# Kernel tuning notes

Hardware: AMD Instinct MI355X
Metric: run time of the kernel (lower is better)

The kernel has to match this reference:

```python
import jax, jax.numpy as jnp
from jax import lax

D_MODEL = 1024
BATCH = 2
SEQ = 8192
DEPTH = 4

HEAD_DIM = 128
N_Q_HEADS = 8
N_KV_HEADS = 2
Q_PER_KV = N_Q_HEADS // N_KV_HEADS
ATTN_WIDTH = N_Q_HEADS * HEAD_DIM
KV_WIDTH = N_KV_HEADS * HEAD_DIM
WINDOW = 128
BLOCK = 128
ROPE_THETA = 10000.0

D_RNN = D_MODEL
N_RNN_BLOCKS = 8
RNN_BLOCK_W = D_RNN // N_RNN_BLOCKS
CONV_W = 4
LRU_C = 8.0

N_IN = ATTN_WIDTH + 2 * KV_WIDTH + 2 * D_RNN + 2 * D_MODEL
SPLITS = [ATTN_WIDTH,
          ATTN_WIDTH + KV_WIDTH,
          ATTN_WIDTH + 2 * KV_WIDTH,
          ATTN_WIDTH + 2 * KV_WIDTH + D_RNN,
          ATTN_WIDTH + 2 * KV_WIDTH + 2 * D_RNN,
          ATTN_WIDTH + 2 * KV_WIDTH + 2 * D_RNN + D_MODEL]

N_GROUPS = 4
EXPERTS_PER_GROUP = 8
N_EXPERTS = N_GROUPS * EXPERTS_PER_GROUP
TOP_K = 2
D_EXPERT = 512
MOE_BLOCK = 128

ALPHA = (2 * DEPTH) ** 0.25
BETA = (8 * DEPTH) ** -0.25
LN_EPS = 1e-5


def layer_norm(x, g, b):
    xf = x.astype(jnp.float32)
    mu = xf.mean(-1, keepdims=True)
    var = jnp.square(xf - mu).mean(-1, keepdims=True)
    y = (xf - mu) * lax.rsqrt(var + LN_EPS) * g.astype(jnp.float32) + b.astype(jnp.float32)
    return y.astype(x.dtype)


def rope(t):
    S = t.shape[1]
    inv = ROPE_THETA ** (-jnp.arange(0, HEAD_DIM, 2, dtype=jnp.float32) / HEAD_DIM)
    ang = jnp.arange(S, dtype=jnp.float32)[:, None] * inv[None, :]
    cos = jnp.cos(ang)[None, :, None, :]
    sin = jnp.sin(ang)[None, :, None, :]
    tf = t.astype(jnp.float32)
    t1, t2 = tf[..., : HEAD_DIM // 2], tf[..., HEAD_DIM // 2:]
    return jnp.concatenate([t1 * cos - t2 * sin, t2 * cos + t1 * sin], axis=-1).astype(t.dtype)


def window_attention(q, k, v, sink):
    B, S = q.shape[0], q.shape[1]
    nb = S // BLOCK
    qb = q.reshape(B, nb, BLOCK, N_KV_HEADS, Q_PER_KV, HEAD_DIM)

    def neighbours(t):
        tp = jnp.pad(t, ((0, 0), (BLOCK, BLOCK), (0, 0), (0, 0)))
        tp = tp.reshape(B, nb + 2, BLOCK, N_KV_HEADS, HEAD_DIM)
        return jnp.concatenate([tp[:, :-2], tp[:, 1:-1], tp[:, 2:]], axis=2)

    kw, vw = neighbours(k), neighbours(v)
    s = jnp.einsum('bnqhgd,bnkhd->bnhgqk', qb, kw,
                   preferred_element_type=jnp.float32) * (HEAD_DIM ** -0.5)
    qi = jnp.arange(BLOCK)[:, None]
    kj = jnp.arange(3 * BLOCK)[None, :]
    rel = kj - BLOCK - qi
    kpos = jnp.arange(nb)[:, None, None] * BLOCK + kj[None] - BLOCK
    mask = (jnp.abs(rel) <= WINDOW)[None] & (kpos >= 0) & (kpos < S)
    s = jnp.where(mask[None, :, None, None], s, -1e30)
    sk = sink.astype(jnp.float32).reshape(1, 1, N_KV_HEADS, Q_PER_KV, 1, 1)
    m = jnp.maximum(s.max(-1, keepdims=True), sk)
    p = jnp.exp(s - m)
    denom = p.sum(-1, keepdims=True) + jnp.exp(sk - m)
    p = (p / denom).astype(v.dtype)
    o = jnp.einsum('bnhgqk,bnkhd->bnqhgd', p, vw)
    return o.reshape(B, S, ATTN_WIDTH)


def centred_conv(x, w, b):
    S = x.shape[1]
    left = CONV_W // 2
    xp = jnp.pad(x, ((0, 0), (left, CONV_W - 1 - left), (0, 0)))
    y = xp[:, 0:S] * w[0]
    for tap in range(1, CONV_W):
        y = y + xp[:, tap:tap + S] * w[tap]
    return y + b


def block_diag(x, w, b):
    B, S = x.shape[0], x.shape[1]
    y = jnp.einsum('bsnc,ncd->bsnd', x.reshape(B, S, N_RNN_BLOCKS, RNN_BLOCK_W), w)
    return y.reshape(B, S, D_RNN) + b


def linear_scan(a, u):
    def comb(left, right):
        a1, b1 = left
        a2, b2 = right
        return a1 * a2, a2 * b1 + b2
    _, h = lax.associative_scan(comb, (a, u), axis=1)
    return h


def rg_lru(xc, w_r, b_r, w_i, b_i, lam, reverse):
    r = jax.nn.sigmoid(block_diag(xc, w_r, b_r).astype(jnp.float32))
    i = jax.nn.sigmoid(block_diag(xc, w_i, b_i).astype(jnp.float32))
    log_a = -LRU_C * r * jax.nn.softplus(-lam.astype(jnp.float32))
    a = jnp.exp(log_a)
    mult = jnp.sqrt(-jnp.expm1(2.0 * log_a))
    u = xc.astype(jnp.float32) * i * mult
    if reverse:
        h = jnp.flip(linear_scan(jnp.flip(a, 1), jnp.flip(u, 1)), 1)
    else:
        h = linear_scan(a, u)
    return h


def mixer(x, w_in, w_sink, w_conv, b_conv, w_rec_gate, b_rec_gate, w_in_gate, b_in_gate,
          lru_lambda, w_attn_o, w_rnn_o, w_out):
    B, S = x.shape[0], x.shape[1]
    z = x @ w_in
    q, k, v, xr, yr, ga, gr = jnp.split(z, SPLITS, axis=-1)
    q = rope(q.reshape(B, S, N_Q_HEADS, HEAD_DIM))
    k = rope(k.reshape(B, S, N_KV_HEADS, HEAD_DIM))
    v = v.reshape(B, S, N_KV_HEADS, HEAD_DIM)
    y_attn = window_attention(q, k, v, w_sink) @ w_attn_o

    xc = centred_conv(xr, w_conv, b_conv)
    h = (rg_lru(xc, w_rec_gate[0], b_rec_gate[0], w_in_gate[0], b_in_gate[0], lru_lambda[0], False)
         + rg_lru(xc, w_rec_gate[1], b_rec_gate[1], w_in_gate[1], b_in_gate[1], lru_lambda[1], True))
    y_rnn = (h.astype(x.dtype) * jax.nn.gelu(yr, approximate=True)) @ w_rnn_o

    merged = jax.nn.sigmoid(ga) * y_attn + jax.nn.sigmoid(gr) * y_rnn
    return merged @ w_out


def hier_moe(x, w_rg, b_rg, w_re, b_re, w_g, w_u, w_d):
    B, S, D = x.shape
    T = B * S
    xt = x.reshape(T, D)
    g_prob = jax.nn.softmax((xt @ w_rg + b_rg).astype(jnp.float32), axis=-1)
    g_val, g_idx = lax.top_k(g_prob, 1)
    e_logits = (xt @ w_re + b_re).astype(jnp.float32).reshape(T, N_GROUPS, EXPERTS_PER_GROUP)
    e_in_group = jnp.take_along_axis(e_logits, g_idx[:, :, None], axis=1)[:, 0]
    top_l, top_i = lax.top_k(e_in_group, TOP_K)
    gate = jax.nn.softmax(top_l, axis=-1) * g_val

    eid = (g_idx * EXPERTS_PER_GROUP + top_i).reshape(-1)
    tok = jnp.repeat(jnp.arange(T, dtype=jnp.int32), TOP_K)
    wt = gate.reshape(-1).astype(x.dtype)
    n_assign = T * TOP_K
    order = jnp.argsort(eid)
    se = eid[order]
    counts = jnp.bincount(eid, length=N_EXPERTS)
    starts = jnp.cumsum(counts) - counts
    pcounts = (counts + MOE_BLOCK - 1) // MOE_BLOCK * MOE_BLOCK
    pends = jnp.cumsum(pcounts)
    pstarts = pends - pcounts
    dest = pstarts[se] + jnp.arange(n_assign, dtype=jnp.int32) - starts[se]
    n_blocks = -(-n_assign // MOE_BLOCK) + N_EXPERTS
    n_rows = n_blocks * MOE_BLOCK
    buf_tok = jnp.full((n_rows,), T, jnp.int32).at[dest].set(tok[order])
    buf_w = jnp.zeros((n_rows,), x.dtype).at[dest].set(wt[order])
    block_e = jnp.minimum(jnp.searchsorted(pends, jnp.arange(n_blocks) * MOE_BLOCK, side='right'),
                          N_EXPERTS - 1)
    x_pad = jnp.concatenate([xt, jnp.zeros((1, D), xt.dtype)], axis=0)
    xb = x_pad[buf_tok].reshape(n_blocks, MOE_BLOCK, D)

    def expert_block(args):
        xblk, e = args
        hid = jax.nn.silu(xblk @ w_g[e]) * (xblk @ w_u[e])
        return hid @ w_d[e]

    yb = lax.map(expert_block, (xb, block_e)).reshape(n_rows, D) * buf_w[:, None]
    out = jnp.zeros((T + 1, D), x.dtype).at[buf_tok].add(yb)[:T]
    return out.reshape(B, S, D)


def setup_inputs(seed: int = 0) -> dict:
    key = jax.random.key(seed)
    ks = jax.random.split(key, 24)
    f32 = jnp.float32

    def nrm(k, shape, scale):
        return jax.random.normal(k, shape, f32) * scale

    x = nrm(ks[0], (BATCH, SEQ, D_MODEL), 1.0)
    col_scale = jnp.concatenate([jnp.ones((ATTN_WIDTH + KV_WIDTH,), f32),
                                 jnp.full((KV_WIDTH,), BETA, f32),
                                 jnp.ones((2 * D_RNN + 2 * D_MODEL,), f32)])
    w_in = nrm(ks[1], (DEPTH, D_MODEL, N_IN), D_MODEL ** -0.5) * col_scale
    w_sink = nrm(ks[2], (DEPTH, N_Q_HEADS), 0.5)
    w_conv = nrm(ks[3], (DEPTH, CONV_W, D_RNN), CONV_W ** -0.5)
    b_conv = nrm(ks[4], (DEPTH, D_RNN), 0.02)
    w_rec_gate = nrm(ks[5], (DEPTH, 2, N_RNN_BLOCKS, RNN_BLOCK_W, RNN_BLOCK_W), RNN_BLOCK_W ** -0.5)
    b_rec_gate = nrm(ks[6], (DEPTH, 2, D_RNN), 0.02)
    w_in_gate = nrm(ks[7], (DEPTH, 2, N_RNN_BLOCKS, RNN_BLOCK_W, RNN_BLOCK_W), RNN_BLOCK_W ** -0.5)
    b_in_gate = nrm(ks[8], (DEPTH, 2, D_RNN), 0.02)
    u = jax.random.uniform(ks[9], (DEPTH, 2, D_RNN), f32, 0.9, 0.999)
    s = u ** (1.0 / LRU_C)
    lru_lambda = jnp.log(s) - jnp.log1p(-s)
    w_attn_o = nrm(ks[10], (DEPTH, ATTN_WIDTH, D_MODEL), ATTN_WIDTH ** -0.5 * BETA)
    w_rnn_o = nrm(ks[11], (DEPTH, D_RNN, D_MODEL), D_RNN ** -0.5 * BETA)
    w_out = nrm(ks[12], (DEPTH, D_MODEL, D_MODEL), D_MODEL ** -0.5 * BETA)
    ln_g = 1.0 + nrm(ks[13], (DEPTH, 2, D_MODEL), 0.02)
    ln_b = nrm(ks[14], (DEPTH, 2, D_MODEL), 0.02)
    w_router_group = nrm(ks[15], (DEPTH, D_MODEL, N_GROUPS), D_MODEL ** -0.5)
    b_router_group = nrm(ks[16], (DEPTH, N_GROUPS), 0.01)
    w_router_expert = nrm(ks[17], (DEPTH, D_MODEL, N_EXPERTS), D_MODEL ** -0.5)
    b_router_expert = nrm(ks[18], (DEPTH, N_EXPERTS), 0.01)
    w_exp_gate = nrm(ks[19], (DEPTH, N_EXPERTS, D_MODEL, D_EXPERT), D_MODEL ** -0.5)
    w_exp_up = nrm(ks[20], (DEPTH, N_EXPERTS, D_MODEL, D_EXPERT), D_MODEL ** -0.5 * BETA)
    w_exp_down = nrm(ks[21], (DEPTH, N_EXPERTS, D_EXPERT, D_MODEL), D_EXPERT ** -0.5 * BETA)
    return {"x": x, "w_in": w_in, "w_sink": w_sink, "w_conv": w_conv, "b_conv": b_conv,
            "w_rec_gate": w_rec_gate, "b_rec_gate": b_rec_gate,
            "w_in_gate": w_in_gate, "b_in_gate": b_in_gate, "lru_lambda": lru_lambda,
            "w_attn_o": w_attn_o, "w_rnn_o": w_rnn_o, "w_out": w_out,
            "ln_g": ln_g, "ln_b": ln_b,
            "w_router_group": w_router_group, "b_router_group": b_router_group,
            "w_router_expert": w_router_expert, "b_router_expert": b_router_expert,
            "w_exp_gate": w_exp_gate, "w_exp_up": w_exp_up, "w_exp_down": w_exp_down}


def reference(x, w_in, w_sink, w_conv, b_conv, w_rec_gate, b_rec_gate, w_in_gate, b_in_gate,
              lru_lambda, w_attn_o, w_rnn_o, w_out, ln_g, ln_b,
              w_router_group, b_router_group, w_router_expert, b_router_expert,
              w_exp_gate, w_exp_up, w_exp_down):
    for l in range(DEPTH):
        mix = mixer(x, w_in[l], w_sink[l], w_conv[l], b_conv[l], w_rec_gate[l], b_rec_gate[l],
                    w_in_gate[l], b_in_gate[l], lru_lambda[l], w_attn_o[l], w_rnn_o[l], w_out[l])
        x = layer_norm(ALPHA * x + mix, ln_g[l, 0], ln_b[l, 0])
        ffn = hier_moe(x, w_router_group[l], b_router_group[l], w_router_expert[l], b_router_expert[l],
                       w_exp_gate[l], w_exp_up[l], w_exp_down[l])
        x = layer_norm(ALPHA * x + ffn, ln_g[l, 1], ln_b[l, 1])
    return x
```

## Files before the change

### kernel.hip

```cpp
#include <hip/hip_runtime.h>
#include <hip/hip_bf16.h>
#include <cstdio>
#include <cstdint>

#ifndef MK_ONE_LAUNCH
#define MK_ONE_LAUNCH 1
#endif
#ifndef EN_ATTN
#define EN_ATTN 1
#endif
#ifndef EN_RNN
#define EN_RNN 1
#endif
#ifndef EN_MOE
#define EN_MOE 1
#endif

constexpr int DM = 1024, NBATCH = 2, SEQ = 8192, TOK = NBATCH * SEQ, DEPTH = 4;
constexpr int HD = 128, NQH = 8, NKVH = 2, KVW = NKVH * HD, WIN = 128;
constexpr int NIN = 5632;
constexpr int NEXP = 32, DEXP = 512, MOE_ROWS_MAX = 40960, MOE_TILES_MAX = 160;
constexpr float ALPHA = 1.6817928305074292f;
constexpr float LN_EPS = 1e-5f;
constexpr int CHUNK = 128, NCHUNK = SEQ / CHUNK;
// ... 481 lines not shown
    TOut* Ow = cur.O + (size_t)(wid * QBLK) * OS;
#pragma unroll
    for (int r = 0; r < 16; ++r) { const int orow = crow(r, hi);
#pragma unroll
        for (int d0 = 0; d0 < 4; ++d0) { const float v = o[d0][r] * rli[r];
            if constexpr (same_t<TOut, float>::v) { Ow[(size_t)orow * OS + d0 * 32 + r32] = v; }
            else { const float vn = __shfl_xor(v, 1);
                   if ((r32 & 1) == 0) *(unsigned*)(Ow + (size_t)orow * OS + d0 * 32 + r32) = cvtpk(v, vn); } } }
    if constexpr (F32) {
#pragma unroll
        for (int d0 = 0; d0 < 8; ++d0) S.qr[d0] = pack8(S.tq[2 * d0], S.tq[2 * d0 + 1]); }
    __syncthreads();
#undef RESC
#undef KBASE
#undef ACT
#undef MASKT
#undef SEAM_K0
#undef HALF_STEP
}
#undef ROW
#undef VMW
#undef VMWN
#undef SLOAD_H
#undef SWRITE_HK
#undef SWRITE_HV
#undef SWRITE_H
#undef SLOAD_F
#undef SWRITE_KF
#undef SWRITE_VF


}
#undef KSWZ
#undef SBAR

constexpr int NWAVES = 8, NTHREADS = NWAVES * 64;
constexpr size_t MiB = 1u << 20;
constexpr size_t WS_CTL = 0, CTL_ZERO_BYTES = 1 * MiB;
constexpr size_t WS_WIN = 2 * MiB;
constexpr size_t WS_WAO = 46 * MiB, WS_WRO = 54 * MiB, WS_WOUT = 62 * MiB;
constexpr size_t WS_WG = 70 * MiB;
constexpr size_t WS_WR = 74 * MiB;
constexpr size_t WS_RCOS = 75 * MiB, WS_RSIN = 77 * MiB;
constexpr size_t WS_SP = 79 * MiB;
constexpr size_t WS_ROUTE = 80 * MiB;
constexpr size_t WS_SUMM = 82 * MiB;
constexpr size_t WS_WGU = 96 * MiB;
constexpr size_t WS_WD = 352 * MiB;
constexpr size_t WS_XB = 480 * MiB;
constexpr size_t WS_X1 = 512 * MiB;
constexpr size_t WS_XRES = 576 * MiB;
constexpr size_t WS_Q = 640 * MiB, WS_K = 672 * MiB, WS_V = 680 * MiB, WS_XR = 688 * MiB, WS_YG = 720 * MiB, WS_GA = 752 * MiB, WS_GR = 784 * MiB;
constexpr size_t WS_AO = 816 * MiB, WS_HG = 848 * MiB, WS_YA = 880 * MiB, WS_MG = 912 * MiB, WS_END = 944 * MiB;
constexpr size_t WS_XS = 640 * MiB;
constexpr size_t WS_HID = 720 * MiB;
constexpr size_t WS_YB = 760 * MiB;
constexpr size_t RT_TOKE = 0, RT_TOKPOS = 131072, RT_TOKW = 262144, RT_SLOT = 393216, RT_ROWW = 557056, RT_TILEE = 720896, RT_BLKCNT = 786432;
constexpr int CW_BAR = 4096;
constexpr int CW_CNT = 16384;

constexpr int LDS_BYTES = 147456;

#define GAS __attribute__((address_space(1)))
#define LAS __attribute__((address_space(3)))
typedef unsigned short bf16raw;
typedef unsigned v4u __attribute__((ext_vector_type(4)));
typedef unsigned v2u __attribute__((ext_vector_type(2)));
typedef float f32x4 __attribute__((ext_vector_type(4)));
typedef float f32x2 __attribute__((ext_vector_type(2)));
typedef short bf16x8 __attribute__((ext_vector_type(8)));
#define LDS_WAIT() asm volatile("s_waitcnt lgkmcnt(0)" ::: "memory")
__device__ __forceinline__ unsigned f2bf(float f) { unsigned u = __builtin_bit_cast(unsigned, f); return (u + 0x7fffu + ((u >> 16) & 1u)) >> 16; }
__device__ __forceinline__ unsigned pk2(float lo, float hi) { return f2bf(lo) | (f2bf(hi) << 16); }
__device__ __forceinline__ float bflo(unsigned w) { return __builtin_bit_cast(float, w << 16); }
__device__ __forceinline__ float bfhi(unsigned w) { return __builtin_bit_cast(float, w & 0xffff0000u); }
__device__ __forceinline__ float wave_sum(float v) {
#pragma unroll
    for (int o = 1; o < 64; o <<= 1) v += __shfl_xor(v, o);
    return v;
}

#define XB_TMO      128
#define XB_XCNT(j)  (256  + 64 * (j))
#define XB_XSUB(j)  (1280 + 64 * (j))
#define XB_XGEN(j)  (2304 + 64 * (j))
#define XB_TOP      3328
#define XB_TOPGEN   3392
#define XCD_BAR_WORDS 3456
#define XB_SPIN_CAP (1u << 18)

__device__ __forceinline__ unsigned xb_ld(unsigned* p)              { return __hip_atomic_load(p, __ATOMIC_RELAXED, __HIP_MEMORY_SCOPE_AGENT); }
__device__ __forceinline__ unsigned xb_add(unsigned* p, unsigned v) { return __hip_atomic_fetch_add(p, v, __ATOMIC_RELAXED, __HIP_MEMORY_SCOPE_AGENT); }
__device__ __forceinline__ unsigned xb_xcc_id() { return (unsigned)__builtin_amdgcn_s_getreg((3 << 11) | 20) & 0xFu; }
#define XB_SPIN(cond, bar) do { unsigned _sp = 0; while (cond) { __builtin_amdgcn_s_sleep(1); \
    if ((++_sp & 255u) == 0u) { if (xb_ld(&(bar)[XB_TMO])) break; if (_sp > XB_SPIN_CAP) { atomicAdd(&(bar)[XB_TMO], 1u); break; } } } } while (0)

struct XcdBarrier {
    unsigned* bar; unsigned x;
    volatile LAS unsigned* st;
};

__device__ __forceinline__ XcdBarrier xcd_barrier_post(unsigned* bar, volatile LAS unsigned* st) {
    XcdBarrier b; b.bar = bar; b.x = xb_xcc_id(); b.st = st;
    if (threadIdx.x == 0) (void)xb_add(&bar[XB_XCNT(b.x)], 1u);
    return b;
}
__device__ __forceinline__ void xcd_barrier_complete(unsigned* bar, unsigned x, unsigned& nloc, unsigned& nx) {
    const unsigned G = gridDim.x * gridDim.y * gridDim.z;
    unsigned sum, cnt, mine, sp = 0u;
    for (;;) {
        sum = 0u; cnt = 0u; mine = 0u;
#pragma unroll
        for (unsigned j = 0; j < 16; ++j) { const unsigned c = xb_ld(&bar[XB_XCNT(j)]); sum += c; cnt += (c > 0u) ? 1u : 0u; mine = (j == x) ? c : mine; }
        if (sum == G) break;
        __builtin_amdgcn_s_sleep(1);
        if ((++sp & 255u) == 0u) { if (xb_ld(&bar[XB_TMO])) break; if (sp > XB_SPIN_CAP) { atomicAdd(&bar[XB_TMO], 1u); break; } }
    }
    nloc = mine > 0u ? mine : 1u; nx = cnt > 0u ? cnt : 1u;
}

__device__ __forceinline__ void xcd_barrier(const XcdBarrier& b) {
    asm volatile("s_waitcnt vmcnt(0)" ::: "memory");
    __syncthreads();
    if (threadIdx.x == 0) {
        unsigned* bar = b.bar;
        __builtin_amdgcn_s_waitcnt(0);
        unsigned nloc = b.st[0], nx = b.st[1];
        if (nloc == 0u) { xcd_barrier_complete(bar, b.x, nloc, nx); b.st[0] = nloc; b.st[1] = nx; }
        const unsigned old = xb_add(&bar[XB_XSUB(b.x)], 1u);
        const unsigned gen = old / nloc;
        if (old + 1u == (gen + 1u) * nloc) {
            __builtin_amdgcn_fence(__ATOMIC_RELEASE, "agent");
            asm volatile("s_waitcnt vmcnt(0)" ::: "memory");
            const unsigned og = xb_add(&bar[XB_TOP], 1u);
            const unsigned tg = og / nx;
            if (og + 1u == (tg + 1u) * nx) xb_add(&bar[XB_TOPGEN], 1u);
            else XB_SPIN(xb_ld(&bar[XB_TOPGEN]) == tg, bar);
            __builtin_amdgcn_fence(__ATOMIC_ACQUIRE, "agent");
            xb_add(&bar[XB_XGEN(b.x)], 1u);
            asm volatile("s_waitcnt vmcnt(0)" ::: "memory");
        } else {
            XB_SPIN(xb_ld(&bar[XB_XGEN(b.x)]) == gen, bar);
            __builtin_amdgcn_fence(__ATOMIC_ACQUIRE, "agent");
            asm volatile("s_waitcnt vmcnt(0)" ::: "memory");
        }
    }
    __syncthreads();
}
template <int MAP> __device__ __forceinline__ int dest_row(int n, int aux) {
    if (MAP == 1) { if (n >= 1280) return n; const int hb = n & ~127, d = n & 127, dd = d & 63; return hb + 32 * (dd >> 4) + 8 * ((dd >> 2) & 3) + 4 * (d >> 6) + (dd & 3); }
    if (MAP == 2) return 256 * (n >> 7) + 128 * aux + (n & 127);
    return n;
}
template <int MAP> __device__ __forceinline__ void p0_transpose_item(const float* W, int K, int N, bf16raw* WT, int aux, LAS float* scr, int item, int lane) {
    const int nblk = N / 32, kb = item / nblk, nb = item % nblk, k0 = 64 * kb, n0 = 32 * nb;
    float t[32];
#pragma unroll
    for (int i = 0; i < 32; ++i) { const int kk = 2 * i + (lane >> 5); t[i] = __builtin_nontemporal_load(W + (size_t)(k0 + kk) * N + n0 + (lane & 31)); }
#pragma unroll
    for (int i = 0; i < 32; ++i) { const int kk = 2 * i + (lane >> 5); scr[kk * 33 + (lane & 31)] = t[i]; }
    LDS_WAIT(); asm volatile("" ::: "memory");
    const int c = lane & 7;
#pragma unroll
    for (int j = 0; j < 4; ++j) { const int n = (lane >> 3) + 8 * j; const LAS float* s = scr + (8 * c) * 33 + n;
        v4u o; o.x = pk2(s[0 * 33], s[1 * 33]); o.y = pk2(s[2 * 33], s[3 * 33]); o.z = pk2(s[4 * 33], s[5 * 33]); o.w = pk2(s[6 * 33], s[7 * 33]);
        *(v4u*)(WT + (size_t)dest_row<MAP>(n0 + n, aux) * K + k0 + 8 * c) = o; }
    LDS_WAIT(); asm volatile("" ::: "memory");
}
struct Ptrs {
    const float* in[22]; float* out; unsigned char* ws;
};
__device__ __forceinline__ void p0_prologue(const Ptrs& P, LAS unsigned char* lds, int vcu, int G, int wave, int lane) {
    LAS float* scr = (LAS float*)(lds + wave * 16384);
    const int gw = vcu * NWAVES + wave, NGW = G * NWAVES;
    bf16raw* WIN = (bf16raw*)(P.ws + WS_WIN); bf16raw* WAO = (bf16raw*)(P.ws + WS_WAO); bf16raw* WRO = (bf16raw*)(P.ws + WS_WRO); bf16raw* WOUT = (bf16raw*)(P.ws + WS_WOUT);
    bf16raw* WG = (bf16raw*)(P.ws + WS_WG); bf16raw* WGU = (bf16raw*)(P.ws + WS_WGU); bf16raw* WD = (bf16raw*)(P.ws + WS_WD);
    constexpr int I_IN = 16 * (NIN / 32);
    constexpr int I_SQ = 16 * 32;
    constexpr int I_G = 2 * 4;
    constexpr int I_E = 16 * 16;
    constexpr int N_IN = DEPTH * I_IN, N_SQ = DEPTH * I_SQ, N_G = DEPTH * 16 * I_G, N_E = DEPTH * NEXP * I_E;
    constexpr int NITEMS = N_IN + 3 * N_SQ + 2 * N_G + 3 * N_E;
    for (int it = gw; it < NITEMS; it += NGW) {
        int r = it;
        if (r < N_IN) { const int l = r / I_IN; p0_transpose_item<1>(P.in[1] + (size_t)l * DM * NIN, DM, NIN, WIN + (size_t)l * NIN * DM, 0, scr, r % I_IN, lane); continue; } r -= N_IN;
        if (r < N_SQ) { const int l = r / I_SQ; p0_transpose_item<0>(P.in[10] + (size_t)l * DM * DM, DM, DM, WAO + (size_t)l * DM * DM, 0, scr, r % I_SQ, lane); continue; } r -= N_SQ;
        if (r < N_SQ) { const int l = r / I_SQ; p0_transpose_item<0>(P.in[11] + (size_t)l * DM * DM, DM, DM, WRO + (size_t)l * DM * DM, 0, scr, r % I_SQ, lane); continue; } r -= N_SQ;
        if (r < N_SQ) { const int l = r / I_SQ; p0_transpose_item<0>(P.in[12] + (size_t)l * DM * DM, DM, DM, WOUT + (size_t)l * DM * DM, 0, scr, r % I_SQ, lane); continue; } r -= N_SQ;
        if (r < 2 * N_G) { const int gate = r / N_G; r -= gate * N_G; const int mat = r / I_G;
            const int l = mat >> 4, dir = (mat >> 3) & 1, n = mat & 7;
            p0_transpose_item<0>(P.in[gate ? 7 : 5] + (size_t)mat * 16384, 128, 128, WG + ((size_t)((l * 2 + dir) * 2 + gate) * 8 + n) * 16384, 0, scr, r % I_G, lane); continue; } r -= 2 * N_G;
        if (r < 2 * N_E) { const int s = r / N_E; r -= s * N_E; const int le = r / I_E;
            p0_transpose_item<2>(P.in[s ? 20 : 19] + (size_t)le * DM * DEXP, DM, DEXP, WGU + (size_t)le * 1024 * DM, s, scr, r % I_E, lane); continue; } r -= 2 * N_E;
        { const int le = r / I_E; p0_transpose_item<0>(P.in[21] + (size_t)le * DEXP * DM, DEXP, DM, WD + (size_t)le * DM * DEXP, 0, scr, r % I_E, lane); }
    }
    const int gt = gw * 64 + lane, NGT = NGW * 64;
    float* rc = (float*)(P.ws + WS_RCOS); float* rs = (float*)(P.ws + WS_RSIN);
    for (int i = gt; i < SEQ * 64; i += NGT) { const int t = i >> 6, f = i & 63;
        const float inv = (float)pow(10000.0, -(double)f / 64.0); const float ang = (float)t * inv;
        rc[i] = (float)cos((double)ang); rs[i] = (float)sin((double)ang); }
    float* sp = (float*)(P.ws + WS_SP);
    for (int i = gt; i < DEPTH * 2 * 1024; i += NGT) { const double lam = (double)P.in[9][i]; sp[i] = (float)(8.0 * log1p(exp(-lam))); }
    float* wr = (float*)(P.ws + WS_WR);
    for (int i = gt; i < DEPTH * 36 * 1024; i += NGT) { const int l = i / (36 * 1024), o = (i / 1024) % 36, k = i & 1023;
        wr[i] = o < 4 ? P.in[15][((size_t)l * 1024 + k) * 4 + o] : P.in[17][((size_t)l * 1024 + k) * 32 + (o - 4)]; }
    bf16raw* XB = (bf16raw*)(P.ws + WS_XB);
    for (int i = gt; i < TOK * DM / 8; i += NGT) { const f32x4 a = *(const f32x4*)(P.in[0] + (size_t)i * 8), b = *(const f32x4*)(P.in[0] + (size_t)i * 8 + 4);
        v4u o; o.x = pk2(a[0], a[1]); o.y = pk2(a[2], a[3]); o.z = pk2(b[0], b[1]); o.w = pk2(b[2], b[3]); *(v4u*)(XB + (size_t)i * 8) = o; }
}

constexpr int XC_LD = 272;
constexpr int SCAN_XC = 0, SCAN_OUT = 128 * XC_LD, OUT_LD = 528;
typedef float f32x4s __attribute__((ext_vector_type(4)));
template <bool PASS2>
__device__ __forceinline__ void scan_unit(const Ptrs& P, LAS unsigned char* lds, int l, int b, int ch, int n, int tid, int wave, int lane) {
    const bf16raw* XR = (const bf16raw*)(P.ws + WS_XR);
    const int t0 = ch * CHUNK;
    const int col = lane & 15, q = lane >> 4, dcol = 16 * wave + col, gc = n * 128 + dcol;
    const f32x2* SUMM = (const f32x2*)(P.ws + WS_SUMM);
    f32x2 sm[2][16];
    if (PASS2) {
#pragma unroll
        for (int dir = 0; dir < 2; ++dir) {
            const int nlist = dir == 0 ? ch : (NCHUNK - 1 - ch), lo = (q * nlist) >> 2, hi = ((q + 1) * nlist) >> 2;
#pragma unroll
            for (int i = 0; i < 16; ++i) { const int idx = lo + i; const int ic = idx < NCHUNK ? idx : NCHUNK - 1; const int c2 = dir == 0 ? ic : (NCHUNK - 1 - ic);
                const f32x2 s = SUMM[((size_t)((b * 2 + dir) * NCHUNK + c2)) * 1024 + gc];
                sm[dir][i] = idx < hi ? s : (f32x2){1.f, 0.f}; }
        }
    }
    {
        const int cg = tid & 15, tl = tid >> 4, c0 = n * 128 + cg * 8;
        float xv[7][8];
#pragma unroll
        for (int i = 0; i < 7; ++i) { const int t = t0 + 4 * tl - 2 + i; const int tc = t < 0 ? 0 : (t >= SEQ ? SEQ - 1 : t);
            v4u raw = *(const v4u*)(XR + ((size_t)(b * SEQ + tc)) * 1024 + c0);
            if (t != tc) raw = (v4u){0u, 0u, 0u, 0u};
            xv[i][0] = bflo(raw.x); xv[i][1] = bfhi(raw.x); xv[i][2] = bflo(raw.y); xv[i][3] = bfhi(raw.y); xv[i][4] = bflo(raw.z); xv[i][5] = bfhi(raw.z); xv[i][6] = bflo(raw.w); xv[i][7] = bfhi(raw.w); }
        const float* wc = P.in[3] + (size_t)l * 4 * 1024 + c0; const float* bc = P.in[4] + (size_t)l * 1024 + c0;
        float w[4][8], bb[8];
#pragma unroll
        for (int tap = 0; tap < 4; ++tap) { const f32x4 a = *(const f32x4*)(wc + tap * 1024), c = *(const f32x4*)(wc + tap * 1024 + 4);
            w[tap][0] = a[0]; w[tap][1] = a[1]; w[tap][2] = a[2]; w[tap][3] = a[3]; w[tap][4] = c[0]; w[tap][5] = c[1]; w[tap][6] = c[2]; w[tap][7] = c[3]; }
        { const f32x4 a = *(const f32x4*)bc, c = *(const f32x4*)(bc + 4); bb[0] = a[0]; bb[1] = a[1]; bb[2] = a[2]; bb[3] = a[3]; bb[4] = c[0]; bb[5] = c[1]; bb[6] = c[2]; bb[7] = c[3]; }
#pragma unroll
        for (int j = 0; j < 4; ++j) { float o[8];
#pragma unroll
            for (int e = 0; e < 8; ++e) o[e] = bb[e] + w[0][e] * xv[j][e] + w[1][e] * xv[j + 1][e] + w[2][e] * xv[j + 2][e] + w[3][e] * xv[j + 3][e];
            v4u pk; pk.x = pk2(o[0], o[1]); pk.y = pk2(o[2], o[3]); pk.z = pk2(o[4], o[5]); pk.w = pk2(o[6], o[7]);
            *(LAS v4u*)(lds + SCAN_XC + (4 * tl + j) * XC_LD + cg * 16) = pk; }
    }
    __syncthreads();
    const bf16raw* WG = (const bf16raw*)(P.ws + WS_WG);
    bf16x8 Bf[2][2][4];
    float br[2], bi[2], spv[2];
#pragma unroll
    for (int dir = 0; dir < 2; ++dir) {
#pragma unroll
        for (int gate = 0; gate < 2; ++gate)
#pragma unroll
            for (int ks = 0; ks < 4; ++ks) Bf[dir][gate][ks] = *(const bf16x8*)(WG + (((size_t)((l * 2 + dir) * 2 + gate) * 8 + n) * 128 + dcol) * 128 + 32 * ks + 8 * q);
        br[dir] = P.in[6][(size_t)(l * 2 + dir) * 1024 + gc]; bi[dir] = P.in[8][(size_t)(l * 2 + dir) * 1024 + gc]; spv[dir] = ((const float*)(P.ws + WS_SP))[(size_t)(l * 2 + dir) * 1024 + gc] * 1.4426950408889634f;
    }
#pragma unroll
    for (int dir = 0; dir < 2; ++dir) {
        float carry = 0.f, atot = 1.f;
        if (PASS2) {
            float A = 1.f, H = 0.f;
#pragma unroll
            for (int i = 0; i < 16; ++i) { H = sm[dir][i].x * H + sm[dir][i].y; A = A * sm[dir][i].x; }
#pragma unroll
            for (int k = 0; k < 4; ++k) { const float Ak = __shfl(A, col + 16 * k), Hk = __shfl(H, col + 16 * k); carry = Ak * carry + Hk; }
        }
#pragma unroll 1
        for (int half = 0; half < 2; ++half) {
            float Pc[4][4], Sc[4][4], Pa[4], Sa[4];
#pragma unroll
            for (int i = 0; i < 4; ++i) {
                const int kk = half * 4 + i, kb = dir == 0 ? kk : 7 - kk;
                f32x4s accr = {0.f, 0.f, 0.f, 0.f}, acci = {0.f, 0.f, 0.f, 0.f};
#pragma unroll
                for (int ks = 0; ks < 4; ++ks) { const bf16x8 a = *(const LAS bf16x8*)(lds + SCAN_XC + (16 * kb + col) * XC_LD + (32 * ks + 8 * q) * 2);
                    accr = __builtin_amdgcn_mfma_f32_16x16x32_bf16(a, Bf[dir][0][ks], accr, 0, 0, 0);
                    acci = __builtin_amdgcn_mfma_f32_16x16x32_bf16(a, Bf[dir][1][ks], acci, 0, 0, 0); }
                float av[4], uv[4];
#pragma unroll
                for (int j = 0; j < 4; ++j) {
                    const unsigned short xraw = *(const LAS unsigned short*)(lds + SCAN_XC + (16 * kb + 4 * q + j) * XC_LD + dcol * 2);
                    const float xc = __builtin_bit_cast(float, (unsigned)xraw << 16);
                    const float r = pg8::sigmoid_f(accr[j] + br[dir]), ig = pg8::sigmoid_f(acci[j] + bi[dir]);
                    const float la2 = -r * spv[dir];
                    av[j] = __builtin_amdgcn_exp2f(la2);
                    uv[j] = xc * ig * __builtin_amdgcn_sqrtf(__builtin_fmaf(-av[j], av[j], 1.f));
                }
                if (dir == 0) { Pc[i][0] = av[0]; Sc[i][0] = uv[0];
#pragma unroll
                    for (int j = 1; j < 4; ++j) { Pc[i][j] = Pc[i][j - 1] * av[j]; Sc[i][j] = av[j] * Sc[i][j - 1] + uv[j]; } }
                else { Pc[i][3] = av[3]; Sc[i][3] = uv[3];
#pragma unroll
                    for (int j = 2; j >= 0; --j) { Pc[i][j] = Pc[i][j + 1] * av[j]; Sc[i][j] = av[j] * Sc[i][j + 1] + uv[j]; } }
                Pa[i] = dir == 0 ? Pc[i][3] : Pc[i][0]; Sa[i] = dir == 0 ? Sc[i][3] : Sc[i][0];
            }
            float Ak[4][4], Hk[4][4];
#pragma unroll
            for (int i = 0; i < 4; ++i)
#pragma unroll
                for (int k = 0; k < 4; ++k) { const int qq = dir == 0 ? k : 3 - k; Ak[i][k] = __shfl(Pa[i], col + 16 * qq); Hk[i][k] = __shfl(Sa[i], col + 16 * qq); }
            float hs[4];
#pragma unroll
            for (int i = 0; i < 4; ++i) { float run = carry; hs[i] = carry;
#pragma unroll
                for (int k = 0; k < 4; ++k) { const int qq = dir == 0 ? k : 3 - k; if (qq == q) hs[i] = run; run = Ak[i][k] * run + Hk[i][k]; atot *= Ak[i][k]; }
                carry = run; }
            if (PASS2) {
#pragma unroll
                for (int i = 0; i < 4; ++i) { const int kk = half * 4 + i, kb = dir == 0 ? kk : 7 - kk;
#pragma unroll
                    for (int j = 0; j < 4; ++j) { const float h = Sc[i][j] + Pc[i][j] * hs[i];
                        LAS float* op = (LAS float*)(lds + SCAN_OUT + (16 * kb + 4 * q + j) * OUT_LD + dcol * 4);
                        if (dir == 0) *op = h; else *op = *op + h; } }
            }
        }
        if (!PASS2) { if (q == 0) ((f32x2*)(P.ws + WS_SUMM))[((size_t)((b * 2 + dir) * NCHUNK + ch)) * 1024 + gc] = (f32x2){atot, carry}; }
    }
    if (PASS2) {
        __syncthreads();
        const bf16raw* YG = (const bf16raw*)(P.ws + WS_YG); bf16raw* HG = (bf16raw*)(P.ws + WS_HG);
        const int cg = tid & 15, tl = tid >> 4, c0 = n * 128 + cg * 8;
#pragma unroll
        for (int j = 0; j < 4; ++j) { const int t = t0 + 4 * tl + j; const size_t go = ((size_t)(b * SEQ + t)) * 1024 + c0;
            const f32x4 h0 = *(const LAS f32x4*)(lds + SCAN_OUT + (4 * tl + j) * OUT_LD + cg * 32), h1 = *(const LAS f32x4*)(lds + SCAN_OUT + (4 * tl + j) * OUT_LD + cg * 32 + 16); const v4u yv = *(const v4u*)(YG + go);
            v4u o; o.x = pk2(h0[0] * bflo(yv.x), h0[1] * bfhi(yv.x)); o.y = pk2(h0[2] * bflo(yv.y), h0[3] * bfhi(yv.y));
            o.z = pk2(h1[0] * bflo(yv.z), h1[1] * bfhi(yv.z)); o.w = pk2(h1[2] * bflo(yv.w), h1[3] * bfhi(yv.w));
            *(v4u*)(HG + go) = o; }
    }
    __syncthreads();
}

__device__ __forceinline__ void ln1_router_phase(const Ptrs& P, LAS unsigned char* lds, int l, int vcu, int G, int tid, int wave, int lane) {
    float* X1 = (float*)(P.ws + WS_X1); bf16raw* XB = (bf16raw*)(P.ws + WS_XB);
    const float* gam = P.in[13] + (size_t)(l * 2 + 0) * 1024; const float* bet = P.in[14] + (size_t)(l * 2 + 0) * 1024;
    const float* WR = (const float*)(P.ws + WS_WR) + (size_t)l * 36 * 1024;
    LAS int* lcnt = (LAS int*)lds;
    if (tid < NEXP) lcnt[tid] = 0;
    __syncthreads();
    int* tok_e = (int*)(P.ws + WS_ROUTE + RT_TOKE); int* tok_pos = (int*)(P.ws + WS_ROUTE + RT_TOKPOS); float* tok_w = (float*)(P.ws + WS_ROUTE + RT_TOKW);
    f32x4 gv[4], bv[4];
#pragma unroll
    for (int j = 0; j < 4; ++j) { gv[j] = *(const f32x4*)(gam + 4 * lane + 256 * j); bv[j] = *(const f32x4*)(bet + 4 * lane + 256 * j); }
    const float mybias = lane < 4 ? P.in[16][l * 4 + lane] : (lane < 36 ? P.in[18][l * 32 + lane - 4] : 0.f);
    for (int it = 0; it < 2; ++it) { const int m0 = vcu * 64 + wave * 8 + it * 4;
        f32x4 x[4][4]; float lg[4];
#pragma unroll
        for (int r = 0; r < 4; ++r) {
            float* row = X1 + (size_t)(m0 + r) * 1024; float s = 0.f;
#pragma unroll
            for (int j = 0; j < 4; ++j) { x[r][j] = *(const f32x4*)(row + 4 * lane + 256 * j); s += (x[r][j][0] + x[r][j][1]) + (x[r][j][2] + x[r][j][3]); }
            const float mean = wave_sum(s) * (1.f / 1024.f); float s2 = 0.f;
#pragma unroll
            for (int j = 0; j < 4; ++j) { x[r][j] = x[r][j] - mean; s2 += (x[r][j][0] * x[r][j][0] + x[r][j][1] * x[r][j][1]) + (x[r][j][2] * x[r][j][2] + x[r][j][3] * x[r][j][3]); }
            const float rstd = 1.f / sqrtf(wave_sum(s2) * (1.f / 1024.f) + LN_EPS);
#pragma unroll
            for (int j = 0; j < 4; ++j) { x[r][j] = x[r][j] * rstd * gv[j] + bv[j];
                *(f32x4*)(row + 4 * lane + 256 * j) = x[r][j];
                v2u o; o.x = pk2(x[r][j][0], x[r][j][1]); o.y = pk2(x[r][j][2], x[r][j][3]);
                *(v2u*)(XB + (size_t)(m0 + r) * 1024 + 4 * lane + 256 * j) = o; }
            lg[r] = 0.f;
        }
        for (int o = 0; o < 36; ++o) {
            f32x4 w[4];
#pragma unroll
            for (int j = 0; j < 4; ++j) w[j] = *(const f32x4*)(WR + (size_t)o * 1024 + 4 * lane + 256 * j);
#pragma unroll
            for (int r = 0; r < 4; ++r) { float p = 0.f;
#pragma unroll
                for (int j = 0; j < 4; ++j) p += (x[r][j][0] * w[j][0] + x[r][j][1] * w[j][1]) + (x[r][j][2] * w[j][2] + x[r][j][3] * w[j][3]);
                p = wave_sum(p); if (lane == o) lg[r] = p; }
        }
#pragma unroll
        for (int r = 0; r < 4; ++r) {
            const float v = lg[r] + mybias;
            float g[4];
#pragma unroll
            for (int k = 0; k < 4; ++k) g[k] = __shfl(v, k);
            int gi = 0; float gm = g[0];
#pragma unroll
            for (int k = 1; k < 4; ++k) if (g[k] > gm) { gm = g[k]; gi = k; }
            float den = 0.f;
#pragma unroll
            for (int k = 0; k < 4; ++k) den += expf(g[k] - gm);
            const float gval = 1.f / den;
            float e[8];
#pragma unroll
            for (int k = 0; k < 8; ++k) e[k] = __shfl(v, 4 + 8 * gi + k);
            int i1 = 0; float v1 = e[0];
#pragma unroll
            for (int k = 1; k < 8; ++k) if (e[k] > v1) { v1 = e[k]; i1 = k; }
            int i2 = -1; float v2 = 0.f;
#pragma unroll
            for (int k = 0; k < 8; ++k) if (k != i1 && (i2 < 0 || e[k] > v2)) { v2 = e[k]; i2 = k; }
            const float ex = expf(v2 - v1), w1 = gval / (1.f + ex), w2 = gval * ex / (1.f + ex);
            if (lane == 0) { const int m = m0 + r, e1 = gi * 8 + i1, e2 = gi * 8 + i2;
                const int p1 = __hip_atomic_fetch_add(lcnt + e1, 1, __ATOMIC_RELAXED, __HIP_MEMORY_SCOPE_WORKGROUP), p2 = __hip_atomic_fetch_add(lcnt + e2, 1, __ATOMIC_RELAXED, __HIP_MEMORY_SCOPE_WORKGROUP);
                tok_e[2 * m] = e1; tok_pos[2 * m] = p1; tok_w[2 * m] = w1; tok_e[2 * m + 1] = e2; tok_pos[2 * m + 1] = p2; tok_w[2 * m + 1] = w2; }
        }
    }
    __syncthreads();
    if (tid < NEXP) ((int*)(P.ws + WS_ROUTE + RT_BLKCNT))[vcu * NEXP + tid] = lcnt[tid];
    __syncthreads();
}
__device__ __forceinline__ void gather_phase(const Ptrs& P, LAS unsigned char* lds, int l, int vcu, int G, int tid, int wave, int lane) {
    LAS int* ps = (LAS int*)lds;
    const int* blkcnt = (const int*)(P.ws + WS_ROUTE + RT_BLKCNT);
    { const int e = tid & 31, part = tid >> 5; int tot = 0, pre = 0;
#pragma unroll
        for (int i = 0; i < 16; ++i) { const int b2 = part * 16 + i; const int c = blkcnt[b2 * NEXP + e]; tot += c; pre += b2 < vcu ? c : 0; }
        ps[256 + part * 32 + e] = tot; ps[768 + part * 32 + e] = pre; }
    __syncthreads();
    if (tid < NEXP) { int tot = 0, pre = 0;
#pragma unroll
        for (int p2 = 0; p2 < 16; ++p2) { tot += ps[256 + p2 * 32 + tid]; pre += ps[768 + p2 * 32 + tid]; }
        ps[64 + tid] = tot; ps[128 + tid] = pre; }
    __syncthreads();
    if (tid == 0) { int acc = 0; for (int e = 0; e < NEXP; ++e) { ps[e] = acc; acc += (ps[64 + e] + 255) & ~255; } ps[32] = acc; }
    __syncthreads();
    const int* tok_e = (const int*)(P.ws + WS_ROUTE + RT_TOKE); const int* tok_pos = (const int*)(P.ws + WS_ROUTE + RT_TOKPOS); const float* tok_w = (const float*)(P.ws + WS_ROUTE + RT_TOKW);
    int* slot = (int*)(P.ws + WS_ROUTE + RT_SLOT); float* roww = (float*)(P.ws + WS_ROUTE + RT_ROWW); int* tile_e = (int*)(P.ws + WS_ROUTE + RT_TILEE);
    const bf16raw* XB = (const bf16raw*)(P.ws + WS_XB); bf16raw* XS = (bf16raw*)(P.ws + WS_XS);
    for (int i = 0; i < 16; ++i) { const int a = vcu * 128 + wave * 16 + i;
        const int e = tok_e[a], dest = ps[e] + ps[128 + e] + tok_pos[a];
        const v4u* src = (const v4u*)(XB + (size_t)(a >> 1) * 1024); v4u* dst = (v4u*)(XS + (size_t)dest * 1024);
        const v4u a0 = src[lane], a1 = src[64 + lane]; dst[lane] = a0; dst[64 + lane] = a1;
        if (lane == 0) { slot[dest] = a; roww[dest] = tok_w[a]; }
    }
    const int total = ps[32];
    for (int r = (vcu * NTHREADS + tid); r < total; r += G * NTHREADS) {
        int e = 0;
#pragma unroll 1
        for (int k = 1; k < NEXP; ++k) if (r >= ps[k]) e = k;
        if (r - ps[e] >= ps[64 + e]) { slot[r] = -1; roww[r] = 0.f; }
    }
    if (vcu == 0) {
        const int nt = total >> 8;
        for (int t = tid; t < nt; t += NTHREADS) { int e = 0;
#pragma unroll 1
            for (int k = 1; k < NEXP; ++k) if (t * 256 >= ps[k]) e = k;
            tile_e[t] = e; }
        if (tid == 0) tile_e[MOE_TILES_MAX] = nt;
    }
    __syncthreads();
}
__device__ __forceinline__ void ln2_phase(const Ptrs& P, int l, float* dstf, bool use_moe, int vcu, int G, int wave, int lane) {
    const float* X1 = (const float*)(P.ws + WS_X1); bf16raw* XB = (bf16raw*)(P.ws + WS_XB); const bf16raw* YB = (const bf16raw*)(P.ws + WS_YB);
    const float* gam = P.in[13] + (size_t)(l * 2 + 1) * 1024; const float* bet = P.in[14] + (size_t)(l * 2 + 1) * 1024;
    const int gw = vcu * NWAVES + wave, NGW = G * NWAVES;
    f32x4 gv[4], bv[4];
#pragma unroll
    for (int j = 0; j < 4; ++j) { gv[j] = *(const f32x4*)(gam + 4 * lane + 256 * j); bv[j] = *(const f32x4*)(bet + 4 * lane + 256 * j); }
    for (int m = gw; m < TOK; m += NGW) {
        f32x4 x[4]; float s = 0.f;
#pragma unroll
        for (int j = 0; j < 4; ++j) { x[j] = *(const f32x4*)(X1 + (size_t)m * 1024 + 4 * lane + 256 * j) * ALPHA;
            if (use_moe) { const v2u y0 = *(const v2u*)(YB + (size_t)(2 * m) * 1024 + 4 * lane + 256 * j), y1 = *(const v2u*)(YB + (size_t)(2 * m + 1) * 1024 + 4 * lane + 256 * j);
                x[j][0] += bflo(y0.x) + bflo(y1.x); x[j][1] += bfhi(y0.x) + bfhi(y1.x); x[j][2] += bflo(y0.y) + bflo(y1.y); x[j][3] += bfhi(y0.y) + bfhi(y1.y); }
            s += (x[j][0] + x[j][1]) + (x[j][2] + x[j][3]); }
        const float mean = wave_sum(s) * (1.f / 1024.f); float s2 = 0.f;
#pragma unroll
        for (int j = 0; j < 4; ++j) { x[j] = x[j] - mean; s2 += (x[j][0] * x[j][0] + x[j][1] * x[j][1]) + (x[j][2] * x[j][2] + x[j][3] * x[j][3]); }
        const float rstd = 1.f / sqrtf(wave_sum(s2) * (1.f / 1024.f) + LN_EPS);
#pragma unroll
        for (int j = 0; j < 4; ++j) { x[j] = x[j] * rstd * gv[j] + bv[j];
            *(f32x4*)(dstf + (size_t)m * 1024 + 4 * lane + 256 * j) = x[j];
            v2u o; o.x = pk2(x[j][0], x[j][1]); o.y = pk2(x[j][2], x[j][3]);
// ... 170 lines not shown
```

Measured before the change: 3.866 ms.

## Restructure RG-LRU chunk scan: swizzled LDS, per-lane 16-step scans, prescaled gate weights

The gate weights and biases are prescaled by -log2(e) at transpose and load time, so each sigmoid becomes exp2 followed by rcp and the bias is folded into the MFMA accumulator init. The LDS layout for the conv output gets an XOR-style chunk swizzle to cut bank conflicts on the MFMA A-operand reads. Rows are remapped so each lane owns 16 consecutive timesteps, which allows a serial 16-step scan per lane with only one shuffle-combine round per half instead of four. The x values are pulled out through an extra MFMA against a one-hot selector matrix instead of scalar LDS loads. The cost is an extra MFMA, more live registers and more index arithmetic.

After: 3.828 ms. Within noise of the previous version (-1.0%).

```diff
diff --git a/kernel.hip b/kernel.hip
--- a/kernel.hip
+++ b/kernel.hip
@@ -657,13 +657,13 @@
     if (MAP == 2) return 256 * (n >> 7) + 128 * aux + (n & 127);
     return n;
 }
-template <int MAP> __device__ __forceinline__ void p0_transpose_item(const float* W, int K, int N, bf16raw* WT, int aux, LAS float* scr, int item, int lane) {
+template <int MAP> __device__ __forceinline__ void p0_transpose_item(const float* W, int K, int N, bf16raw* WT, int aux, LAS float* scr, int item, int lane, float scale = 1.f) {
     const int nblk = N / 32, kb = item / nblk, nb = item % nblk, k0 = 64 * kb, n0 = 32 * nb;
     float t[32];
 #pragma unroll
     for (int i = 0; i < 32; ++i) { const int kk = 2 * i + (lane >> 5); t[i] = __builtin_nontemporal_load(W + (size_t)(k0 + kk) * N + n0 + (lane & 31)); }
 #pragma unroll
-    for (int i = 0; i < 32; ++i) { const int kk = 2 * i + (lane >> 5); scr[kk * 33 + (lane & 31)] = t[i]; }
+    for (int i = 0; i < 32; ++i) { const int kk = 2 * i + (lane >> 5); scr[kk * 33 + (lane & 31)] = t[i] * scale; }
     LDS_WAIT(); asm volatile("" ::: "memory");
     const int c = lane & 7;
 #pragma unroll
@@ -694,7 +694,7 @@
         if (r < N_SQ) { const int l = r / I_SQ; p0_transpose_item<0>(P.in[12] + (size_t)l * DM * DM, DM, DM, WOUT + (size_t)l * DM * DM, 0, scr, r % I_SQ, lane); continue; } r -= N_SQ;
         if (r < 2 * N_G) { const int gate = r / N_G; r -= gate * N_G; const int mat = r / I_G;
             const int l = mat >> 4, dir = (mat >> 3) & 1, n = mat & 7;
-            p0_transpose_item<0>(P.in[gate ? 7 : 5] + (size_t)mat * 16384, 128, 128, WG + ((size_t)((l * 2 + dir) * 2 + gate) * 8 + n) * 16384, 0, scr, r % I_G, lane); continue; } r -= 2 * N_G;
+            p0_transpose_item<0>(P.in[gate ? 7 : 5] + (size_t)mat * 16384, 128, 128, WG + ((size_t)((l * 2 + dir) * 2 + gate) * 8 + n) * 16384, 0, scr, r % I_G, lane, -1.4426950408889634f); continue; }     r -= 2 * N_G;
         if (r < 2 * N_E) { const int s = r / N_E; r -= s * N_E; const int le = r / I_E;
             p0_transpose_item<2>(P.in[s ? 20 : 19] + (size_t)le * DM * DEXP, DM, DEXP, WGU + (size_t)le * 1024 * DM, s, scr, r % I_E, lane); continue; } r -= 2 * N_E;
         { const int le = r / I_E; p0_transpose_item<0>(P.in[21] + (size_t)le * DEXP * DM, DEXP, DM, WD + (size_t)le * DM * DEXP, 0, scr, r % I_E, lane); }
@@ -717,6 +717,7 @@
 constexpr int XC_LD = 272;
 constexpr int SCAN_XC = 0, SCAN_OUT = 128 * XC_LD, OUT_LD = 528;
 typedef float f32x4s __attribute__((ext_vector_type(4)));
+__device__ __forceinline__ int xc_off(int row, int chunk) { return row * XC_LD + (((chunk + 4 * (row >> 4)) & 15) << 4); }
 template <bool PASS2>
 __device__ __forceinline__ void scan_unit(const Ptrs& P, LAS unsigned char* lds, int l, int b, int ch, int n, int tid, int wave, int lane) {
     const bf16raw* XR = (const bf16raw*)(P.ws + WS_XR);
@@ -753,20 +754,27 @@
 #pragma unroll
             for (int e = 0; e < 8; ++e) o[e] = bb[e] + w[0][e] * xv[j][e] + w[1][e] * xv[j + 1][e] + w[2][e] * xv[j + 2][e] + w[3][e] * xv[j + 3][e];
             v4u pk; pk.x = pk2(o[0], o[1]); pk.y = pk2(o[2], o[3]); pk.z = pk2(o[4], o[5]); pk.w = pk2(o[6], o[7]);
-            *(LAS v4u*)(lds + SCAN_XC + (4 * tl + j) * XC_LD + cg * 16) = pk; }
+            *(LAS v4u*)(lds + SCAN_XC + xc_off(4 * tl + j, cg)) = pk; }
     }
     __syncthreads();
     const bf16raw* WG = (const bf16raw*)(P.ws + WS_WG);
     bf16x8 Bf[2][2][4];
-    float br[2], bi[2], spv[2];
+    float br[2], bi[2], nsp2[2];
 #pragma unroll
     for (int dir = 0; dir < 2; ++dir) {
 #pragma unroll
         for (int gate = 0; gate < 2; ++gate)
 #pragma unroll
             for (int ks = 0; ks < 4; ++ks) Bf[dir][gate][ks] = *(const bf16x8*)(WG + (((size_t)((l * 2 + dir) * 2 + gate) * 8 + n) * 128 + dcol) * 128 + 32 * ks + 8 * q);
-        br[dir] = P.in[6][(size_t)(l * 2 + dir) * 1024 + gc]; bi[dir] = P.in[8][(size_t)(l * 2 + dir) * 1024 + gc]; spv[dir] = ((const float*)(P.ws + WS_SP))[(size_t)(l * 2 + dir) * 1024 + gc] * 1.4426950408889634f;
-    }
+        br[dir] = -1.4426950408889634f * P.in[6][(size_t)(l * 2 + dir) * 1024 + gc]; bi[dir] = -1.4426950408889634f * P.in[8][(size_t)(l * 2 + dir) * 1024 + gc];
+        nsp2[dir] = -1.4426950408889634f * ((const float*)(P.ws + WS_SP))[(size_t)(l * 2 + dir) * 1024 + gc];
+    }
+    bf16x8 Bsel;
+    { const int jt = 16 * (wave & 1) + col - 8 * q; v4u w;
+      w.x = (jt == 0 ? 0x3F80u : 0u) | (jt == 1 ? 0x3F800000u : 0u); w.y = (jt == 2 ? 0x3F80u : 0u) | (jt == 3 ? 0x3F800000u : 0u);
+      w.z = (jt == 4 ? 0x3F80u : 0u) | (jt == 5 ? 0x3F800000u : 0u); w.w = (jt == 6 ? 0x3F80u : 0u) | (jt == 7 ? 0x3F800000u : 0u);
+      Bsel = __builtin_bit_cast(bf16x8, w); }
+    const int wsel = wave >> 1;
 #pragma unroll
     for (int dir = 0; dir < 2; ++dir) {
         float carry = 0.f, atot = 1.f;
@@ -778,52 +786,50 @@
             for (int k = 0; k < 4; ++k) { const float Ak = __shfl(A, col + 16 * k), Hk = __shfl(H, col + 16 * k); carry = Ak * carry + Hk; }
         }
 #pragma unroll 1
-        for (int half = 0; half < 2; ++half) {
-            float Pc[4][4], Sc[4][4], Pa[4], Sa[4];
+        for (int hh = 0; hh < 2; ++hh) {
+            const int tb = 64 * (dir == 0 ? hh : 1 - hh);
+            float e1[16], e2[16], xq[16];
 #pragma unroll
             for (int i = 0; i < 4; ++i) {
-                const int kk = half * 4 + i, kb = dir == 0 ? kk : 7 - kk;
-                f32x4s accr = {0.f, 0.f, 0.f, 0.f}, acci = {0.f, 0.f, 0.f, 0.f};
-#pragma unroll
-                for (int ks = 0; ks < 4; ++ks) { const bf16x8 a = *(const LAS bf16x8*)(lds + SCAN_XC + (16 * kb + col) * XC_LD + (32 * ks + 8 * q) * 2);
+                const int row = tb + 16 * (col >> 2) + 4 * i + (col & 3);
+                f32x4s accr = {br[dir], br[dir], br[dir], br[dir]}, acci = {bi[dir], bi[dir], bi[dir], bi[dir]}, accx = {0.f, 0.f, 0.f, 0.f};
+#pragma unroll
+                for (int ks = 0; ks < 4; ++ks) { const bf16x8 a = *(const LAS bf16x8*)(lds + SCAN_XC + xc_off(row, 4 * ks + q));
                     accr = __builtin_amdgcn_mfma_f32_16x16x32_bf16(a, Bf[dir][0][ks], accr, 0, 0, 0);
                     acci = __builtin_amdgcn_mfma_f32_16x16x32_bf16(a, Bf[dir][1][ks], acci, 0, 0, 0); }
-                float av[4], uv[4];
-#pragma unroll
-                for (int j = 0; j < 4; ++j) {
-                    const unsigned short xraw = *(const LAS unsigned short*)(lds + SCAN_XC + (16 * kb + 4 * q + j) * XC_LD + dcol * 2);
-                    const float xc = __builtin_bit_cast(float, (unsigned)xraw << 16);
-                    const float r = pg8::sigmoid_f(accr[j] + br[dir]), ig = pg8::sigmoid_f(acci[j] + bi[dir]);
-                    const float la2 = -r * spv[dir];
-                    av[j] = __builtin_amdgcn_exp2f(la2);
-                    uv[j] = xc * ig * __builtin_amdgcn_sqrtf(__builtin_fmaf(-av[j], av[j], 1.f));
-                }
-                if (dir == 0) { Pc[i][0] = av[0]; Sc[i][0] = uv[0];
-#pragma unroll
-                    for (int j = 1; j < 4; ++j) { Pc[i][j] = Pc[i][j - 1] * av[j]; Sc[i][j] = av[j] * Sc[i][j - 1] + uv[j]; } }
-                else { Pc[i][3] = av[3]; Sc[i][3] = uv[3];
-#pragma unroll
-                    for (int j = 2; j >= 0; --j) { Pc[i][j] = Pc[i][j + 1] * av[j]; Sc[i][j] = av[j] * Sc[i][j + 1] + uv[j]; } }
-                Pa[i] = dir == 0 ? Pc[i][3] : Pc[i][0]; Sa[i] = dir == 0 ? Sc[i][3] : Sc[i][0];
+                { const bf16x8 a = *(const LAS bf16x8*)(lds + SCAN_XC + xc_off(row, 4 * wsel + q)); accx = __builtin_amdgcn_mfma_f32_16x16x32_bf16(a, Bsel, accx, 0, 0, 0); }
+#pragma unroll
+                for (int j = 0; j < 4; ++j) { e1[4 * i + j] = accr[j]; e2[4 * i + j] = acci[j]; xq[4 * i + j] = accx[j]; }
             }
-            float Ak[4][4], Hk[4][4];
-#pragma unroll
-            for (int i = 0; i < 4; ++i)
-#pragma unroll
-                for (int k = 0; k < 4; ++k) { const int qq = dir == 0 ? k : 3 - k; Ak[i][k] = __shfl(Pa[i], col + 16 * qq); Hk[i][k] = __shfl(Sa[i], col + 16 * qq); }
-            float hs[4];
-#pragma unroll
-            for (int i = 0; i < 4; ++i) { float run = carry; hs[i] = carry;
-#pragma unroll
-                for (int k = 0; k < 4; ++k) { const int qq = dir == 0 ? k : 3 - k; if (qq == q) hs[i] = run; run = Ak[i][k] * run + Hk[i][k]; atot *= Ak[i][k]; }
-                carry = run; }
+            float av[16], uv[16];
+#pragma unroll
+            for (int t = 0; t < 16; ++t) { e1[t] = __builtin_amdgcn_exp2f(e1[t]); e2[t] = __builtin_amdgcn_exp2f(e2[t]); }
+#pragma unroll
+            for (int t = 0; t < 16; ++t) { e1[t] = __builtin_amdgcn_rcpf(1.f + e1[t]); e2[t] = __builtin_amdgcn_rcpf(1.f + e2[t]); }
+#pragma unroll
+            for (int t = 0; t < 16; ++t) av[t] = __builtin_amdgcn_exp2f(nsp2[dir] * e1[t]);
+#pragma unroll
+            for (int t = 0; t < 16; ++t) uv[t] = xq[t] * e2[t] * __builtin_amdgcn_sqrtf(__builtin_fmaf(-av[t], av[t], 1.f));
+            float Pc[16], Sc[16];
+            if (dir == 0) { Pc[0] = av[0]; Sc[0] = uv[0];
+#pragma unroll
+                for (int t = 1; t < 16; ++t) { Pc[t] = Pc[t - 1] * av[t]; Sc[t] = av[t] * Sc[t - 1] + uv[t]; } }
+            else { Pc[15] = av[15]; Sc[15] = uv[15];
+#pragma unroll
+                for (int t = 14; t >= 0; --t) { Pc[t] = Pc[t + 1] * av[t]; Sc[t] = av[t] * Sc[t + 1] + uv[t]; } }
+            const float Pa = dir == 0 ? Pc[15] : Pc[0], Sa = dir == 0 ? Sc[15] : Sc[0];
+            float hs = carry, run = carry;
+#pragma unroll
+            for (int k = 0; k < 4; ++k) { const int qq = dir == 0 ? k : 3 - k;
+                const float Ak = __shfl(Pa, col + 16 * qq), Hk = __shfl(Sa, col + 16 * qq);
+                if (qq == q) hs = run;
+                run = Ak * run + Hk; atot *= Ak; }
+            carry = run;
             if (PASS2) {
 #pragma unroll
-                for (int i = 0; i < 4; ++i) { const int kk = half * 4 + i, kb = dir == 0 ? kk : 7 - kk;
-#pragma unroll
-                    for (int j = 0; j < 4; ++j) { const float h = Sc[i][j] + Pc[i][j] * hs[i];
-                        LAS float* op = (LAS float*)(lds + SCAN_OUT + (16 * kb + 4 * q + j) * OUT_LD + dcol * 4);
-                        if (dir == 0) *op = h; else *op = *op + h; } }
+                for (int t = 0; t < 16; ++t) { const float h = Sc[t] + Pc[t] * hs;
+                    LAS float* op = (LAS float*)(lds + SCAN_OUT + (tb + 16 * q + t) * OUT_LD + dcol * 4);
+                    if (dir == 0) *op = h; else *op = *op + h; }
             }
         }
         if (!PASS2) { if (q == 0) ((f32x2*)(P.ws + WS_SUMM))[((size_t)((b * 2 + dir) * NCHUNK + ch)) * 1024 + gc] = (f32x2){atot, carry}; }
```
